# Kernel tuning notes

Measured on AMD Instinct MI355X. Metric: run time of the kernel, lower is better.

The kernel has to match this reference:

```python
"""One post-norm (DeepNorm) hybrid encoder layer with parallel head groups.

Inputs:
  x         (BATCH, SEQ, D_MODEL) float32  token states
  mem       (BATCH, N_MEM, D_MODEL) float32  fixed memory tokens
  positions (BATCH, SEQ) int32  absolute token positions (rotary)
  + per-layer parameters stacked on a leading DEPTH axis.
Output: (BATCH, SEQ, D_MODEL).

Layer: h <- LayerNorm(alpha*h + W_out concat_g[ RMSNorm_g(mixer_g) * SiLU(gate_g) ])
with head groups: A = bidirectional dilated sliding-window attention (3 dilation
patterns merged by softmax denominators, partial rotary), B = multi-head latent
attention (low-rank q / kv, decoupled rotary key), M = cross-attention into mem.
"""
import jax, jax.numpy as jnp
from jax import lax
import numpy as np

D_MODEL = 1024
BATCH = 16
SEQ = 2048
DEPTH = 1

D_MIX = 2 * D_MODEL
A_HEADS = 16
A_HEAD_DIM = 64
A_WIDTH = A_HEADS * A_HEAD_DIM
A_ROT_DIM = A_HEAD_DIM // 4
DILATED_PATTERNS = ((128, 1), (512, 4), (2048, 16))
MLA_HEADS = 8
MLA_Q_RANK = 256
MLA_KV_RANK = 128
MLA_NOPE_DIM = 64
MLA_ROPE_DIM = 32
MLA_V_DIM = 64
MLA_WIDTH = MLA_HEADS * MLA_V_DIM
N_MEM = 256
MEM_HEADS = 4
MEM_HEAD_DIM = 128
MEM_WIDTH = MEM_HEADS * MEM_HEAD_DIM

ROPE_THETA = 500000.0
Q_BLOCK = 128
NORM_EPS = 1e-5
NEG_INF = -1e30
DEEPNORM_ALPHA = (2 * DEPTH) ** 0.25
DEEPNORM_BETA = (8 * DEPTH) ** -0.25

IN_SPLITS = (A_WIDTH, A_WIDTH, A_WIDTH, A_WIDTH,
             MLA_Q_RANK, MLA_KV_RANK, MLA_ROPE_DIM, MLA_WIDTH,
             MEM_WIDTH, MEM_WIDTH)
D_IN = sum(IN_SPLITS)


def _layer_norm(x, g, b):
    xf = x.astype(jnp.float32)
    mu = jnp.mean(xf, axis=-1, keepdims=True)
    var = jnp.mean(jnp.square(xf - mu), axis=-1, keepdims=True)
    return ((xf - mu) * lax.rsqrt(var + NORM_EPS) * g.astype(jnp.float32) + b.astype(jnp.float32)).astype(x.dtype)


def _rms_norm(x, g, out_dtype):
    xf = x.astype(jnp.float32)
    ms = jnp.mean(jnp.square(xf), axis=-1, keepdims=True)
    return (xf * lax.rsqrt(ms + NORM_EPS) * g.astype(jnp.float32)).astype(out_dtype)


def _rope(x, pos):
    """Rotate-half rotary on all of x's last dim. x: (B,S,H,R), pos: (B,S)."""
    r = x.shape[-1]
    inv_freq = ROPE_THETA ** (-(jnp.arange(0, r, 2, dtype=jnp.float32) / r))
    ang = pos.astype(jnp.float32)[..., None] * inv_freq
    cos, sin = jnp.cos(ang)[:, :, None, :], jnp.sin(ang)[:, :, None, :]
    xf = x.astype(jnp.float32)
    x1, x2 = xf[..., : r // 2], xf[..., r // 2:]
    return jnp.concatenate([x1 * cos - x2 * sin, x2 * cos + x1 * sin], axis=-1).astype(x.dtype)


def _partial_rope(x, pos):
    return jnp.concatenate([_rope(x[..., :A_ROT_DIM], pos), x[..., A_ROT_DIM:]], axis=-1)


def _window_attn(q, k, v, n_side):
    """Centred sliding window (|offset| <= n_side) via banded blocks of n_side queries.
    q,k: (N,L,H,E), v: (N,L,H,Ev). Returns normalised output (N,L,H,Ev) and lse (N,L,H)."""
    n, length, h, e = q.shape
    blk = n_side
    nb = -(-length // blk)
    pad = nb * blk - length
    qb = jnp.pad(q, ((0, 0), (0, pad), (0, 0), (0, 0))).reshape(n, nb, blk, h, e).astype(jnp.float32)

    def bands(t):
        tb = jnp.pad(t, ((0, 0), (blk, pad + blk), (0, 0), (0, 0))).reshape(n, nb + 2, blk, h, t.shape[-1])
        return jnp.concatenate([tb[:, :-2], tb[:, 1:-1], tb[:, 2:]], axis=2).astype(jnp.float32)

    kb, vb = bands(k), bands(v)
    qpos = jnp.arange(nb)[:, None] * blk + jnp.arange(blk)[None, :]
    kpos = (jnp.arange(nb)[:, None] - 1) * blk + jnp.arange(3 * blk)[None, :]
    off = kpos[:, None, :] - qpos[:, :, None]
    valid = (jnp.abs(off) <= n_side) & (kpos[:, None, :] >= 0) & (kpos[:, None, :] < length)
    s = jnp.einsum('nbqhe,nbkhe->nbhqk', qb, kb) * (e ** -0.5)
    s = jnp.where(valid[None, :, None], s, NEG_INF)
    m = jnp.max(s, axis=-1, keepdims=True)
    p = jnp.exp(s - m)
    den = jnp.sum(p, axis=-1, keepdims=True)
    o = jnp.einsum('nbhqk,nbkhe->nbqhe', p / den, vb).reshape(n, nb * blk, h, vb.shape[-1])[:, :length]
    lse = (m + jnp.log(den))[..., 0]
    lse = lse.transpose(0, 1, 3, 2).reshape(n, nb * blk, h)[:, :length]
    return o, lse


def _dilated_attention(q, k, v):
    """LongNet-style mixture of dilations, bidirectional. q,k,v: (B,S,H,E)."""
    b, s, h, e = q.shape
    outs, lses = [], []
    for window, dil in DILATED_PATTERNS:
        n_side = window // (2 * dil)
        length = s // dil

        def to_sub(t):
            return t.reshape(b, length, dil, h, t.shape[-1]).transpose(0, 2, 1, 3, 4).reshape(b * dil, length, h, t.shape[-1])

        o, lse = _window_attn(to_sub(q), to_sub(k), to_sub(v), n_side)
        outs.append(o.reshape(b, dil, length, h, e).transpose(0, 2, 1, 3, 4).reshape(b, s, h, e))
        lses.append(lse.reshape(b, dil, length, h).transpose(0, 2, 1, 3).reshape(b, s, h))
    w = jax.nn.softmax(jnp.stack(lses, axis=0), axis=0)
    return jnp.einsum('gbsh,gbshe->bshe', w, jnp.stack(outs, axis=0))


def _mla_attention(q_nope, q_rope, k_nope, k_rope, v):
    """Dense bidirectional MLA, swept over query blocks.
    q_nope,k_nope: (B,S,H,Dn); q_rope: (B,S,H,Dr); k_rope: (B,S,Dr) shared; v: (B,S,H,Dv)."""
    b, s, h, _ = q_nope.shape
    scale = (MLA_NOPE_DIM + MLA_ROPE_DIM) ** -0.5
    nq = s // Q_BLOCK
    kn, kr, vf = k_nope.astype(jnp.float32), k_rope.astype(jnp.float32), v.astype(jnp.float32)

    def blocks(t):
        return t.reshape((b, nq, Q_BLOCK) + t.shape[2:]).swapaxes(0, 1)

    def one_block(args):
        qn, qr = args
        sc = (jnp.einsum('bqhe,bkhe->bhqk', qn.astype(jnp.float32), kn)
              + jnp.einsum('bqhr,bkr->bhqk', qr.astype(jnp.float32), kr)) * scale
        p = jax.nn.softmax(sc, axis=-1)
        return jnp.einsum('bhqk,bkhe->bqhe', p, vf)

    o = lax.map(one_block, (blocks(q_nope), blocks(q_rope)))
    return o.swapaxes(0, 1).reshape(b, s, h, v.shape[-1])


def _memory_attention(q, k, v):
    """q: (B,S,H,E); k,v: (B,M,H,E); no positions on memory."""
    sc = jnp.einsum('bshe,bmhe->bhsm', q.astype(jnp.float32), k.astype(jnp.float32)) * (q.shape[-1] ** -0.5)
    p = jax.nn.softmax(sc, axis=-1)
    return jnp.einsum('bhsm,bmhe->bshe', p, v.astype(jnp.float32))


def _hybrid_layer(h, pos, mem, w_in, g_cq, g_ckv, w_uq, w_ukv, w_mem_kv,
                  g_out_a, g_out_b, g_out_m, w_out, g_post, b_post):
    b, s, _ = h.shape
    dt = h.dtype
    idx = [int(i) for i in np.cumsum(IN_SPLITS)[:-1]]
    proj = h @ w_in
    a_q, a_k, a_v, a_g, c_q, c_kv, b_kr, b_g, m_q, m_g = jnp.split(proj, idx, axis=-1)

    hd = (b, s, A_HEADS, A_HEAD_DIM)
    y_a = _dilated_attention(_partial_rope(a_q.reshape(hd), pos),
                             _partial_rope(a_k.reshape(hd), pos),
                             a_v.reshape(hd)).reshape(b, s, A_WIDTH)

    q = (_rms_norm(c_q, g_cq, dt) @ w_uq).reshape(b, s, MLA_HEADS, MLA_NOPE_DIM + MLA_ROPE_DIM)
    q_nope, q_rope = q[..., :MLA_NOPE_DIM], _rope(q[..., MLA_NOPE_DIM:], pos)
    kv = (_rms_norm(c_kv, g_ckv, dt) @ w_ukv).reshape(b, s, MLA_HEADS, MLA_NOPE_DIM + MLA_V_DIM)
    k_nope, v = kv[..., :MLA_NOPE_DIM], kv[..., MLA_NOPE_DIM:]
    k_rope = _rope(b_kr[:, :, None, :], pos)[:, :, 0]
    y_b = _mla_attention(q_nope, q_rope, k_nope, k_rope, v).reshape(b, s, MLA_WIDTH)

    mkv = mem @ w_mem_kv
    mk = mkv[..., :MEM_WIDTH].reshape(b, -1, MEM_HEADS, MEM_HEAD_DIM)
    mv = mkv[..., MEM_WIDTH:].reshape(b, -1, MEM_HEADS, MEM_HEAD_DIM)
    y_m = _memory_attention(m_q.reshape(b, s, MEM_HEADS, MEM_HEAD_DIM), mk, mv).reshape(b, s, MEM_WIDTH)

    y = jnp.concatenate([_rms_norm(y_a, g_out_a, dt) * jax.nn.silu(a_g),
                         _rms_norm(y_b, g_out_b, dt) * jax.nn.silu(b_g),
                         _rms_norm(y_m, g_out_m, dt) * jax.nn.silu(m_g)], axis=-1)
    sub = y @ w_out
    return _layer_norm(DEEPNORM_ALPHA * h + sub, g_post, b_post)


def setup_inputs(seed: int = 0) -> dict:
    key = jax.random.key(seed)
    ks = jax.random.split(key, 20)
    f32 = jnp.float32

    def nrm(k, shape, fan_in, scale=1.0):
        return jax.random.normal(k, shape, f32) * (fan_in ** -0.5) * scale

    def gain(k, shape):
        return 1.0 + 0.02 * jax.random.normal(k, shape, f32)

    x = jax.random.normal(ks[0], (BATCH, SEQ, D_MODEL), f32)
    mem = jax.random.normal(ks[1], (BATCH, N_MEM, D_MODEL), f32)
    offsets = jax.random.randint(ks[2], (BATCH, 1), 0, 4096, dtype=jnp.int32)
    positions = offsets + jnp.arange(SEQ, dtype=jnp.int32)[None, :]
    return {
        "x": x,
        "mem": mem,
        "positions": positions,
        "g_emb": gain(ks[3], (D_MODEL,)),
        "b_emb": 0.02 * jax.random.normal(ks[4], (D_MODEL,), f32),
        "w_in": nrm(ks[5], (DEPTH, D_MODEL, D_IN), D_MODEL),
        "g_cq": gain(ks[6], (DEPTH, MLA_Q_RANK)),
        "g_ckv": gain(ks[7], (DEPTH, MLA_KV_RANK)),
        "w_uq": nrm(ks[8], (DEPTH, MLA_Q_RANK, MLA_HEADS * (MLA_NOPE_DIM + MLA_ROPE_DIM)), MLA_Q_RANK),
        "w_ukv": nrm(ks[9], (DEPTH, MLA_KV_RANK, MLA_HEADS * (MLA_NOPE_DIM + MLA_V_DIM)), MLA_KV_RANK),
        "w_mem_kv": nrm(ks[10], (DEPTH, D_MODEL, 2 * MEM_WIDTH), D_MODEL),
        "g_out_a": gain(ks[11], (DEPTH, A_WIDTH)),
        "g_out_b": gain(ks[12], (DEPTH, MLA_WIDTH)),
        "g_out_m": gain(ks[13], (DEPTH, MEM_WIDTH)),
        "w_out": nrm(ks[14], (DEPTH, D_MIX, D_MODEL), D_MIX, DEEPNORM_BETA),
        "g_post": gain(ks[15], (DEPTH, D_MODEL)),
        "b_post": 0.02 * jax.random.normal(ks[16], (DEPTH, D_MODEL), f32),
    }


def reference(x, mem, positions, g_emb, b_emb, w_in, g_cq, g_ckv, w_uq, w_ukv, w_mem_kv,
              g_out_a, g_out_b, g_out_m, w_out, g_post, b_post):
    h = _layer_norm(x, g_emb, b_emb)
    for l in range(DEPTH):
        h = _hybrid_layer(h, positions, mem, w_in[l], g_cq[l], g_ckv[l], w_uq[l], w_ukv[l], w_mem_kv[l],
                          g_out_a[l], g_out_b[l], g_out_m[l], w_out[l], g_post[l], b_post[l])
    return h
```

## Files before the change

kernel.hip:

```cpp
#include <hip/hip_runtime.h>
#include <hip/hip_cooperative_groups.h>
#include <cstdio>
#include <cstdint>
namespace cg = cooperative_groups;

#define LAS __attribute__((address_space(3)))
#define DI __device__ __forceinline__
typedef unsigned short bf16_t;
typedef short bf16x8 __attribute__((ext_vector_type(8)));
typedef short s16x4 __attribute__((ext_vector_type(4)));
typedef float f32x4 __attribute__((ext_vector_type(4)));
typedef float f32x2 __attribute__((ext_vector_type(2)));
typedef float f32x16 __attribute__((ext_vector_type(16)));
typedef unsigned u32x4 __attribute__((ext_vector_type(4)));
typedef unsigned u32x2 __attribute__((ext_vector_type(2)));
typedef __bf16 bf16x2_t __attribute__((ext_vector_type(2)));

constexpr int BATCH = 16, SEQ = 2048, DM = 1024, T = BATCH * SEQ, NMEM = 256;
constexpr int N1 = 6144;
constexpr int NP = 3072, WOFF = 3072;
constexpr int C_AG = 0, C_BG = 1024, C_MG = 1536, C_MQ = 2048, C_CQ = 2560, C_CKV = 2816, C_KR = 2944;
constexpr float EPS = 1e-5f;
constexpr float LOG2E = 1.4426950408889634f;
constexpr float ALPHA = 1.189207115002721f;
// ... 350 lines not shown
        LAS char* kb = lds + b * BUF; LAS char* vb = kb + KT;
#pragma unroll
        for (int i = 0; i < KI; ++i) { const int c = tid + i * NTHREADS; if (NKC % NTHREADS == 0 || c < NKC) { const int r = c / KCH, j = c % KCH; *(LAS u32x4*)(kb + r * KP + j * 16) = kreg[i]; } }
#pragma unroll
        for (int i = 0; i < VI; ++i) { const int c = tid + i * NTHREADS; if (NVC % NTHREADS == 0 || c < NVC) { const int r = c / VCH, j = c % VCH; *(LAS u32x4*)(vb + r * VP + j * 16) = vreg[i]; } }
    };
    f32x16 o[QT][NDT]; float mrun[QT], lrun[QT];
#pragma unroll
    for (int qt = 0; qt < QT; ++qt) { mrun[qt] = NEGBIG; lrun[qt] = 0.f;
#pragma unroll
        for (int d = 0; d < NDT; ++d)
#pragma unroll
            for (int i = 0; i < 16; ++i) o[qt][d][i] = 0.f; }
    const int i16 = lane & 15, tq = i16 >> 2, tp = i16 & 3, blk = (lane >> 4) & 1;
    const int voff = (4 * h + tq) * VP + (16 * blk + 4 * tp) * 2;
    const int NT = nkeys / 64;
    load_regs(0); store_lds(0);
#pragma unroll
    for (int qt = 0; qt < QT; ++qt)
#pragma unroll
        for (int s = 0; s < NKS; ++s) asm volatile("" : "+v"(qf[qt][s]));
    __syncthreads();
    for (int t = 0; t < NT; ++t) {
        if (t + 1 < NT) load_regs(t + 1);
        const LAS char* kb = lds + (t & 1) * BUF; const LAS char* vb = kb + KT;
#pragma unroll
        for (int sub = 0; sub < 2; ++sub) {
            f32x16 sc[QT];
#pragma unroll
            for (int qt = 0; qt < QT; ++qt)
#pragma unroll
                for (int i = 0; i < 16; ++i) sc[qt][i] = 0.f;
            __builtin_amdgcn_s_setprio(1);
#pragma unroll
            for (int s = 0; s < NKS; ++s) {
                const bf16x8 a0 = *(const LAS bf16x8*)(kb + (32 * sub + r32) * KP + (16 * s + 8 * h) * 2);
#pragma unroll
                for (int qt = 0; qt < QT; ++qt) sc[qt] = MFMA32(a0, qf[qt][s], sc[qt]);
            }
            __builtin_amdgcn_s_setprio(0);
            bf16x8 pb[QT][2];
#pragma unroll
            for (int qt = 0; qt < QT; ++qt) {
                float mx = max16(sc[qt]); mx = xhalf_max(mx);
                const float mnew = fmaxf(mrun[qt], mx);
                if (__builtin_amdgcn_ballot_w64(mnew > mrun[qt]) != 0ull) {
                    const float alpha = fast_exp2(mrun[qt] - mnew); lrun[qt] = lrun[qt] * alpha;
#pragma unroll
                    for (int d = 0; d < NDT; ++d) o[qt][d] = o[qt][d] * alpha;
                }
                mrun[qt] = mnew;
                float rs = 0.f;
#pragma unroll
                for (int i = 0; i < 16; ++i) { sc[qt][i] = fast_exp2(sc[qt][i] - mnew); rs += sc[qt][i]; }
                lrun[qt] = lrun[qt] + rs;
                pb[qt][0] = pack8(sc[qt], 0); pb[qt][1] = pack8(sc[qt], 1);
            }
#pragma unroll
            for (int ks = 0; ks < 2; ++ks) {
                const LAS char* vr = vb + voff + (32 * sub + 16 * ks) * VP;
#pragma unroll
                for (int d = 0; d < NDT; ++d) {
                    const s16x4 lo = vtr(vr + d * 64), hi = vtr(vr + 8 * VP + d * 64);
                    const bf16x8 va = __builtin_shufflevector(lo, hi, 0, 1, 2, 3, 4, 5, 6, 7);
#pragma unroll
                    for (int qt = 0; qt < QT; ++qt) o[qt][d] = MFMA32(va, pb[qt][ks], o[qt][d]);
                }
            }
        }
        if (t + 1 < NT) store_lds((t + 1) & 1);
        __syncthreads();
    }
#pragma unroll
    for (int qt = 0; qt < QT; ++qt) {
        const float ltot = lrun[qt] + __shfl_xor(lrun[qt], 32), inv = 1.0f / ltot;
        const int row0 = (w * QT + qt) * 32;
        epi_rows<DV>((LAS float*)(lds + w * (32 * (DV + 4) * 4)), o[qt], inv, gate_y + (size_t)row0 * gp, gp, ssq + (size_t)row0 * 32, lane);
    }
    __syncthreads();
}

constexpr int A_OSTP = 64;
DI int a_swz(int row, int chunk) { return ((chunk ^ row ^ (row >> 4)) & 15) * 4; }
constexpr int A_ML_OFF = 256 * A_OSTP * 4, A_VW_OFF = A_ML_OFF + 2048, A_VP = 144, A_VWB = 2 * 32 * A_VP;
struct AHead { const bf16_t* q; const bf16_t* k; const bf16_t* v; bf16_t* gate; };
struct APf { u32x4 kc[4], vc[4]; bf16x8 qf[4]; };
template <int DIL> DI void a_geom(int P0, int w, int r32, int& qpos, int& kb0) {
    if (DIL == 16) { const int cls = w + 8 * (r32 >> 4); qpos = P0 + cls + 16 * (r32 & 15); kb0 = 0; }
    else if (DIL == 4) { const int base = P0 + 128 * (w >> 2) + (w & 3); qpos = base + 4 * r32; kb0 = base - 256; }
    else { const int base = P0 + 32 * w; qpos = base + r32; kb0 = base - 64; }
}
template <int DIL> DI int a_kbase(int w, int kb0, int i) { if (DIL == 16) return (w + 8 * (i >> 2)) + 512 * (i & 3); else return kb0 + DIL * 32 * i; }
DI int a_clamp(int p) { return p < 0 ? 0 : (p > SEQ - 1 ? SEQ - 1 : p); }
template <int DIL> DI void a_issue_kv(APf& pf, const AHead& hp, int kb, int lane) {
    const int kbs = __builtin_amdgcn_readfirstlane(((unsigned)kb < (unsigned)SEQ) ? kb : 0);
    const char* sbk = (const char*)(hp.k + (size_t)kbs * 64); const char* sbv = (const char*)(hp.v + (size_t)kbs * 64);
#pragma unroll
    for (int j = 0; j < 4; ++j) { const int c = lane + 64 * j, r = c >> 3, ch = c & 7; const unsigned vo = (unsigned)(DIL * r * 64 + 8 * ch) * 2u;
        pf.kc[j] = *(const u32x4*)(sbk + vo); pf.vc[j] = *(const u32x4*)(sbv + vo); }
}
template <int DIL> DI void a_first_issue(APf& pf, const AHead& hp, int P0, int w, int lane) {
    const int r32 = lane & 31, h = lane >> 5; int qpos, kb0; a_geom<DIL>(P0, w, r32, qpos, kb0);
    const bf16_t* qr = hp.q + (size_t)qpos * 64 + 8 * h;
#pragma unroll
    for (int s = 0; s < 4; ++s) pf.qf[s] = *(const bf16x8*)(qr + 16 * s);
    a_issue_kv<DIL>(pf, hp, a_kbase<DIL>(w, kb0, 0), lane);
}
template <int DIL, int PASS, class NextFn>
DI void attnA_pass(LAS char* lds, const AHead& hp, float* ssq  , int P0, int w, int lane_, APf& pf, NextFn next_issue) {
    int lane = lane_; asm volatile("" : "+v"(lane));
    const int r32 = lane & 31, h = lane >> 5;
    int qpos, kb0; constexpr int NSUB = (DIL == 16) ? 8 : 5;
    a_geom<DIL>(P0, w, r32, qpos, kb0);
    const int qloc = qpos - P0;
    LAS float* ost = (LAS float*)lds; LAS float* ml = (LAS float*)(lds + A_ML_OFF); LAS char* vw = lds + A_VW_OFF + w * A_VWB;
    f32x16 o[2]; float mrun, lrun;
    if (PASS == 0) {
#pragma unroll
        for (int d = 0; d < 2; ++d)
#pragma unroll
            for (int i = 0; i < 16; ++i) o[d][i] = 0.f;
        mrun = NEGBIG; lrun = 0.f;
    } else {
#pragma unroll
        for (int d = 0; d < 2; ++d)
#pragma unroll
            for (int g = 0; g < 4; ++g) { const f32x4 t4 = *(const LAS f32x4*)(ost + qloc * A_OSTP + a_swz(qloc, 8 * d + 2 * g + h)); o[d][4 * g] = t4[0]; o[d][4 * g + 1] = t4[1]; o[d][4 * g + 2] = t4[2]; o[d][4 * g + 3] = t4[3]; }
        const f32x2 mlv = *(const LAS f32x2*)(ml + qloc * 2); mrun = mlv[0]; lrun = (h == 0) ? mlv[1] : 0.f;
    }
    auto kbase_of = [&](int i) -> int { return a_kbase<DIL>(w, kb0, i); };
    LAS char* kw = vw; LAS char* vw2 = vw + 32 * A_VP;
    auto issue = [&](int i) { a_issue_kv<DIL>(pf, hp, kbase_of(i), lane); };
    auto vstore = [&]() {
#pragma unroll
        for (int j = 0; j < 4; ++j) { const int c = lane + 64 * j, r = c >> 3, ch = c & 7; *(LAS u32x4*)(kw + r * A_VP + ch * 16) = pf.kc[j]; *(LAS u32x4*)(vw2 + r * A_VP + ch * 16) = pf.vc[j]; }
        asm volatile("" ::: "memory");
    };
    const int i16 = lane & 15, tq = i16 >> 2, tp = i16 & 3, blk = (lane >> 4) & 1;
    const int voff = (4 * h + tq) * A_VP + (16 * blk + 4 * tp) * 2;
    const int koff = r32 * A_VP + 16 * h;
    APf pb2;
    a_issue_kv<DIL>(pb2, hp, kbase_of(1), lane);
    auto vstoreB = [&]() {
#pragma unroll
        for (int j = 0; j < 4; ++j) { const int c = lane + 64 * j, r = c >> 3, ch = c & 7; *(LAS u32x4*)(kw + r * A_VP + ch * 16) = pb2.kc[j]; *(LAS u32x4*)(vw2 + r * A_VP + ch * 16) = pb2.vc[j]; }
        asm volatile("" ::: "memory");
    };
    bf16x8 qf[4];
#pragma unroll
    for (int s = 0; s < 4; ++s) qf[s] = pf.qf[s];
    auto compute = [&](int i) {
        const int kb = kbase_of(i);
        bool live;
        if (DIL == 16) { const int t0 = 32 * (i & 3), b16 = P0 >> 4; live = (t0 + 31 >= b16 - 64) && (t0 <= b16 + 79); }
        else live = (unsigned)kb < (unsigned)SEQ;
        if (live) {
        f32x16 st;
#pragma unroll
        for (int j = 0; j < 16; ++j) st[j] = 0.f;
#pragma unroll
        for (int s = 0; s < 4; ++s) { const bf16x8 ka = *(const LAS bf16x8*)(kw + koff + 32 * s); st = MFMA32(ka, qf[s], st); }
        if (DIL == 16) {
            const bool cm = ((i >> 2) == (r32 >> 4));
            const int jq = (P0 >> 4) + (r32 & 15);
            const int tt = cm ? (32 * (i & 3) + 4 * h - jq + 64) : 0x40000000;
#pragma unroll
            for (int j = 0; j < 16; ++j) st[j] = ((unsigned)(tt + ((j & 3) + 8 * (j >> 2))) <= 128u) ? st[j] : NEGBIG;
        } else if (i == 0) {
#pragma unroll
            for (int j = 0; j < 16; ++j) st[j] = (crow(j, h) >= r32) ? st[j] : NEGBIG;
        } else if (i == 4) {
#pragma unroll
            for (int j = 0; j < 16; ++j) st[j] = (crow(j, h) <= r32) ? st[j] : NEGBIG;
        }
        float mx = max16(st); mx = xhalf_max(mx);
        const float mnew = fmaxf(mrun, mx);
        if (__builtin_amdgcn_ballot_w64(mnew > mrun) != 0ull) { const float alpha = fast_exp2(mrun - mnew); lrun = lrun * alpha; o[0] = o[0] * alpha; o[1] = o[1] * alpha; }
        mrun = mnew;
        float rs = 0.f;
#pragma unroll
        for (int j = 0; j < 16; ++j) { st[j] = fast_exp2(st[j] - mnew); rs += st[j]; }
        lrun = lrun + rs;
#pragma unroll
        for (int ks = 0; ks < 2; ++ks) {
            const bf16x8 pb = pack8(st, ks);
            const LAS char* vr = vw2 + voff + (16 * ks) * A_VP;
#pragma unroll
            for (int d = 0; d < 2; ++d) {
                const s16x4 lo = vtr(vr + d * 64), hi = vtr(vr + 8 * A_VP + d * 64);
                const bf16x8 va = __builtin_shufflevector(lo, hi, 0, 1, 2, 3, 4, 5, 6, 7);
                o[d] = MFMA32(va, pb, o[d]);
            }
        }
        }
        asm volatile("" ::: "memory");
    };
    vstore();
#pragma unroll
    for (int s = 0; s < 4; ++s) asm volatile("" : "+v"(qf[s]));
    if (2 < NSUB) issue(2);
    compute(0);
#pragma unroll 1
    for (int i = 1; i < NSUB; i += 2) {
        vstoreB(); if (i + 2 < NSUB) a_issue_kv<DIL>(pb2, hp, kbase_of(i + 2), lane); compute(i);
        if (i + 1 < NSUB) { vstore(); if (i + 3 < NSUB) issue(i + 3); compute(i + 1); }
    }
    next_issue();
    if (PASS < 2) {
#pragma unroll
        for (int d = 0; d < 2; ++d)
#pragma unroll
            for (int g = 0; g < 4; ++g) *(LAS f32x4*)(ost + qloc * A_OSTP + a_swz(qloc, 8 * d + 2 * g + h)) = (f32x4){o[d][4 * g], o[d][4 * g + 1], o[d][4 * g + 2], o[d][4 * g + 3]};
        const float ltot = lrun + __shfl_xor(lrun, 32);
        if (h == 0) *(LAS f32x2*)(ml + qloc * 2) = (f32x2){mrun, ltot};
    } else {
        const float ltot = lrun + __shfl_xor(lrun, 32), inv = 1.0f / ltot;
        const int q0pos = qpos - r32;
        epi_rows<64>((LAS float*)vw, o, inv, hp.gate + (size_t)q0pos * NP, NP, ssq + (size_t)q0pos * 32, lane);
    }
}

DI int win_dst(int n, float& scale) {
    scale = 1.0f;
    if (n < 2048) { const int d = n & 63, base = n - d; if (n < 1024) scale = 0.125f * LOG2E; return base + (d < 16 ? ((d & 7) * 2 + (d >> 3)) : d); }
    if (n < 4096) return n;
    if (n < 4352) return WOFF + C_CQ + (n - 4096);
    if (n < 4480) return WOFF + C_CKV + (n - 4352);
    if (n < 4512) { const int d = n - 4480; return WOFF + C_KR + ((d & 15) * 2 + (d >> 4)); }
    if (n < 5024) return WOFF + C_BG + (n - 4512);
    if (n < 5536) { scale = 0.08838834764831845f * LOG2E; return WOFF + C_MQ + (n - 5024); }
    return WOFF + C_MG + (n - 5536);
}
template <int MODE>
DI void tr_item(const float* W, int K, int N, bf16_t* WT, const float* g0, const float* g1, const float* g2, LAS float* scr, int item, int lane) {
    const int nblk = N / 32, kb = item / nblk, nb = item % nblk, k0 = 64 * kb, n0 = 32 * nb;
    float wv[32];
#pragma unroll
    for (int i = 0; i < 32; ++i) { const int kk = 2 * i + (lane >> 5); wv[i] = W[(size_t)(k0 + kk) * N + n0 + (lane & 31)]; }
#pragma unroll
    for (int i = 0; i < 32; ++i) { const int kk = 2 * i + (lane >> 5); scr[kk * 33 + (lane & 31)] = wv[i]; }
    asm volatile("s_waitcnt lgkmcnt(0)" ::: "memory");
    const int c = lane & 7;
    float gk[8];
#pragma unroll
    for (int e = 0; e < 8; ++e) { const int k = k0 + 8 * c + e;
        if (MODE == 1 || MODE == 2) gk[e] = g0[k];
        else if (MODE == 4) gk[e] = (k < 1024) ? g0[k] : (k < 1536 ? g1[k - 1024] : g2[k - 1536]);
        else gk[e] = 1.0f; }
#pragma unroll
    for (int j = 0; j < 4; ++j) {
        const int nl = (lane >> 3) + 8 * j, n = n0 + nl; float sc = 1.0f; int dst = n;
        if (MODE == 0) dst = win_dst(n, sc);
        if (MODE == 1) { const int hd = n / 96, d = n % 96; sc = 0.10206207261596575f * LOG2E; if (d >= 64) { const int r = d - 64; dst = hd * 96 + 64 + ((r & 15) * 2 + (r >> 4)); } }
        const LAS float* s = scr + (8 * c) * 33 + nl;
        u32x4 o4; o4.x = cvtpk(s[0 * 33] * gk[0] * sc, s[1 * 33] * gk[1] * sc); o4.y = cvtpk(s[2 * 33] * gk[2] * sc, s[3 * 33] * gk[3] * sc);
        o4.z = cvtpk(s[4 * 33] * gk[4] * sc, s[5 * 33] * gk[5] * sc); o4.w = cvtpk(s[6 * 33] * gk[6] * sc, s[7 * 33] * gk[7] * sc);
        *(u32x4*)(WT + (size_t)dst * K + k0 + 8 * c) = o4;
    }
    asm volatile("s_waitcnt lgkmcnt(0)" ::: "memory");
}

__constant__ double INVF_A[8] = {1.0, 0.19390103887252767, 0.037597612875247145, 0.007290216193692821, 0.0014135804504232794, 0.00027409471785274054, 5.3147250536566735e-05, 1.0305307092165658e-05};
__constant__ double INVF_B[16] = {1.0, 0.44034195675670255, 0.19390103887252767, 0.08538276288621138, 0.037597612875247145, 0.016555806424970463, 0.007290216193692821, 0.0032101880639213203,
                                  0.0014135804504232794, 0.0006224587813827168, 0.00027409471785274054, 0.00012069540440475095, 5.3147250536566735e-05, 2.3402964294289857e-05, 1.0305307092165658e-05, 4.537859090181327e-06};


#define XB_TMO      128
#define XB_XCNT(j)  (256  + 64 * (j))
#define XB_XSUB(j)  (1280 + 64 * (j))
#define XB_XGEN(j)  (2304 + 64 * (j))
#define XB_TOP      3328
#define XB_TOPGEN   3392
#define XCD_BAR_WORDS 3456
#define XB_SPIN_CAP (1u << 18)
DI unsigned xb_ld(unsigned* p)              { return __hip_atomic_load(p, __ATOMIC_RELAXED, __HIP_MEMORY_SCOPE_AGENT); }
DI unsigned xb_add(unsigned* p, unsigned v) { return __hip_atomic_fetch_add(p, v, __ATOMIC_RELAXED, __HIP_MEMORY_SCOPE_AGENT); }
DI unsigned xb_xcc_id() { return (unsigned)__builtin_amdgcn_s_getreg((3 << 11) | 20) & 0xFu; }
#define XB_SPIN(cond, bar) do { unsigned _sp = 0; while (cond) { __builtin_amdgcn_s_sleep(1); \
    if ((++_sp & 255u) == 0u) { if (xb_ld(&(bar)[XB_TMO])) break; if (_sp > XB_SPIN_CAP) { atomicAdd(&(bar)[XB_TMO], 1u); break; } } } } while (0)
struct XcdBarrier { unsigned* bar; unsigned x; volatile LAS unsigned* st; };
DI XcdBarrier xcd_barrier_post(unsigned* bar, volatile LAS unsigned* st) {
    XcdBarrier b; b.bar = bar; b.x = xb_xcc_id(); b.st = st;
    if (threadIdx.x == 0) (void)xb_add(&bar[XB_XCNT(b.x)], 1u);
    return b;
}
DI void xcd_barrier_complete(unsigned* bar, unsigned x, unsigned& nloc, unsigned& nx) {
    const unsigned G = gridDim.x * gridDim.y * gridDim.z;
    unsigned sum, cnt, mine, sp = 0u;
    for (;;) {
        sum = 0u; cnt = 0u; mine = 0u;
#pragma unroll
        for (unsigned j = 0; j < 16; ++j) { const unsigned c = xb_ld(&bar[XB_XCNT(j)]); sum += c; cnt += (c > 0u) ? 1u : 0u; mine = (j == x) ? c : mine; }
        if (sum == G) break;
        __builtin_amdgcn_s_sleep(1);
        if ((++sp & 255u) == 0u) { if (xb_ld(&bar[XB_TMO])) break; if (sp > XB_SPIN_CAP) { atomicAdd(&bar[XB_TMO], 1u); break; } }
// ... 67 lines not shown
        LAS float* scr = (LAS float*)(lds + wave * 16384);
        constexpr int I_IN = (1024 / 64) * (6048 / 32), I_UQ = (256 / 64) * (768 / 32), I_UKV = (128 / 64) * (1024 / 32), I_MEM = (1024 / 64) * (1024 / 32), I_OUT = (2048 / 64) * (1024 / 32);
        constexpr int NITEMS = I_IN + I_UQ + I_UKV + I_MEM + I_OUT;
        for (int it = gw; it < NITEMS; it += NGW) {
            int r = it;
            if (r < I_IN) { tr_item<0>(a.w_in, 1024, 6048, WIN, nullptr, nullptr, nullptr, scr, r, lane); continue; } r -= I_IN;
            if (r < I_UQ) { tr_item<1>(a.w_uq, 256, 768, WUQ, a.g_cq, nullptr, nullptr, scr, r, lane); continue; } r -= I_UQ;
            if (r < I_UKV) { tr_item<2>(a.w_ukv, 128, 1024, WUKV, a.g_ckv, nullptr, nullptr, scr, r, lane); continue; } r -= I_UKV;
            if (r < I_MEM) { tr_item<3>(a.w_mem_kv, 1024, 1024, WMEM, nullptr, nullptr, nullptr, scr, r, lane); continue; } r -= I_MEM;
            tr_item<4>(a.w_out, 2048, 1024, WOUT, a.g_out_a, a.g_out_b, a.g_out_m, scr, r, lane);
        }
        for (int i = bx * NTHREADS + tid; i < 96 * 1024 / 8; i += G * NTHREADS) *(u32x4*)(WIN + (size_t)6048 * 1024 + (size_t)i * 8) = (u32x4){0u, 0u, 0u, 0u};
        {
            f32x4 gg[4], bb[4];
#pragma unroll
            for (int j = 0; j < 4; ++j) { gg[j] = *((const f32x4*)a.g_emb + lane + 64 * j); bb[j] = *((const f32x4*)a.b_emb + lane + 64 * j); }
            f32x4 nx[4];
            if (gw < T) {
#pragma unroll
                for (int j = 0; j < 4; ++j) nx[j] = *((const f32x4*)(a.x + (size_t)gw * DM) + lane + 64 * j);
            }
            for (int m = gw; m < T; m += NGW) {
                f32x4 v[4]; float s = 0.f;
#pragma unroll
                for (int j = 0; j < 4; ++j) { v[j] = nx[j]; s += (v[j][0] + v[j][1]) + (v[j][2] + v[j][3]); }
                if (m + NGW < T) {
#pragma unroll
                    for (int j = 0; j < 4; ++j) nx[j] = *((const f32x4*)(a.x + (size_t)(m + NGW) * DM) + lane + 64 * j);
                }
                const float mean = wave_sum(s) * (1.f / DM); float s2 = 0.f;
#pragma unroll
                for (int j = 0; j < 4; ++j) { v[j] = v[j] - mean; s2 += (v[j][0] * v[j][0] + v[j][1] * v[j][1]) + (v[j][2] * v[j][2] + v[j][3] * v[j][3]); }
                const float rstd = 1.0f / sqrtf(wave_sum(s2) * (1.f / DM) + EPS);
                if (lane == 0) *(f32x2*)(XSTAT + (size_t)m * 2) = (f32x2){mean, rstd};
#pragma unroll
                for (int j = 0; j < 4; ++j) {
                    const f32x4 y = v[j] * rstd * gg[j] + bb[j];
                    u32x2 o2; o2.x = cvtpk(y[0], y[1]); o2.y = cvtpk(y[2], y[3]);
                    *((u32x2*)(H + (size_t)m * DM) + lane + 64 * j) = o2;
                }
            }
        }
        for (int m = gw; m < BATCH * NMEM; m += NGW) {
#pragma unroll
            for (int j = 0; j < 4; ++j) { const f32x4 y = *((const f32x4*)(a.mem + (size_t)m * DM) + lane + 64 * j); u32x2 o2; o2.x = cvtpk(y[0], y[1]); o2.y = cvtpk(y[2], y[3]); *((u32x2*)(MEMB + (size_t)m * DM) + lane + 64 * j) = o2; }
        }
        for (int i = bx * NTHREADS + tid; i < T * 24; i += G * NTHREADS) {
            const int t = i / 24, j = i % 24;
            const double p = (double)a.pos[t];
            const double ang = p * (j < 8 ? INVF_A[j] : INVF_B[j - 8]);
            double rev = ang * 0.15915494309189535; rev = rev - floor(rev);
            const float fr = (float)rev;
            const float cs = __builtin_amdgcn_cosf(fr), sn = __builtin_amdgcn_sinf(fr);
            float* d = (j < 8) ? (ROPEA + (size_t)t * 16 + 2 * j) : (ROPEB + (size_t)t * 32 + 2 * (j - 8));
            *(f32x2*)d = (f32x2){cs, sn};
        }
    }
    SEAM(0);
#ifdef EXTRA_SYNC
    for (int e = 0; e < EXTRA_SYNC; ++e) grid.sync();
#endif

    if (IN(1)) for (int rep = 0; rep < REPS(1); ++rep) { if (rep) grid.sync();
        pg8::Gemm g{H, WIN, DM, DM, DM}; pg8::StaticOrder S; S.init(T, N1, G, bx);
        EpiProj E{PROJ, QHB, KRB, ROPEA, ROPEB, SSQQ, SSQKV};
        pg8::gemm_phase<EpiProj, false>(lds, g, S, E);
    }
    SEAM(1);

    if (IN(2)) for (int rep = 0; rep < REPS(2); ++rep) { if (rep) grid.sync();
#ifndef P2_MASK
#define P2_MASK 7
#endif
        const int G3 = (G * 3) / 4, Gm = G - G3; const bool tail = (bx >= G3);
        if (P2_MASK & 1) { pg8::Gemm g{PROJ + C_CQ, WUQ, NP, 256, 256}; pg8::StaticOrder S; S.init(T, 768, G3, tail ? -1 : bx); EpiQ E{QB, ROPEB, SSQQ}; pg8::gemm_phase<EpiQ, false>(lds, g, S, E); }
        if (P2_MASK & 2) { pg8::Gemm g{PROJ + C_CKV, WUKV, NP, 128, 128}; pg8::StaticOrder S; S.init(T, 1024, tail ? Gm : G3, tail ? bx - G3 : bx);
            const int nkv = (T / 256) * 4; if (tail) S.window(nkv - Gm, nkv); else S.window(0, nkv - Gm);
            EpiKV E{KVB, SSQKV}; pg8::gemm_phase<EpiKV, false>(lds, g, S, E); }
        if (P2_MASK & 4) { pg8::Gemm g{MEMB, WMEM, DM, DM, DM}; pg8::StaticOrder S; S.init(BATCH * NMEM, 1024, Gm, tail ? bx - G3 : -1); EpiPlain E{MKV, 1024}; pg8::gemm_phase<EpiPlain, false>(lds, g, S, E); }
    }
    SEAM(2);

    if (IN(3)) {
        constexpr int U_B = BATCH * 8 * 4, U_A = BATCH * 16 * 8, U_M = BATCH * 4 * 8;
        const bool xcdmap = (G % 8 == 0);
        auto unit_of = [&](int it_) -> int {
            if (xcdmap) { const int L = it_ * (G >> 3) + (bx >> 3), g = (L >> 3) * 8 + (bx & 7); return (g >= (U_B + U_A + U_M) / 8) ? -1 : g * 8 + (L & 7); }
            const int u_ = bx + it_ * G; return (u_ >= U_B + U_A + U_M) ? -1 : u_;
        };
        for (int it = 0;; ++it) {
            const int u = unit_of(it); if (u < 0) break;
#ifndef ATT_MASK
#define ATT_MASK 7
#endif
            if (u < U_B) { if (ATT_MASK & 1) {
                const int b = u / 32, hd = (u >> 2) & 7, qb = u & 3; const size_t r0 = (size_t)b * SEQ, rq = r0 + qb * 512;
                const size_t hb = ((size_t)(b * 8 + hd) * SEQ) * 128;
                attn_dense_unit<96, 64, 64, 2>((LAS char*)lds, QB + rq * 768 + hd * 96, 768, KVB + hb, 128, KRB + r0 * 32, 32,
                                            KVB + hb + 64, 128, SEQ, PROJ + rq * NP + C_BG + hd * 64, NP, SSQY + rq * 32 + 16 + hd);
            } } else if (u < U_B + U_A) { if (ATT_MASK & 2) {
                APf pf;
                auto mk_head = [&](int v_) -> AHead { const int b_ = v_ / 128, hd_ = (v_ >> 3) & 15; const size_t hb = ((size_t)(b_ * 16 + hd_) * SEQ) * 64, tq = (size_t)T * 1024;
                    return AHead{QHB + hb, QHB + tq + hb, QHB + 2 * tq + hb, PROJ + (size_t)b_ * SEQ * NP + C_AG + hd_ * 64}; };
                { const int v = u - U_B; const AHead h0 = mk_head(v); a_first_issue<16>(pf, h0, (v & 7) * 256, wave, lane); }
                for (;;) {
                    const int ucur = unit_of(it);
                    const int v = ucur - U_B, b = v / 128, hd = (v >> 3) & 15, blk = v & 7; const int P0 = blk * 256;
                    const AHead hp = mk_head(v);
                    float* ssqa = SSQY + (size_t)b * SEQ * 32 + hd;
                    attnA_pass<16, 0>((LAS char*)lds, hp, ssqa, P0, wave, lane, pf, [&]() { a_first_issue<4>(pf, hp, P0, wave, lane); }); __syncthreads();
                    attnA_pass<4, 1>((LAS char*)lds, hp, ssqa, P0, wave, lane, pf, [&]() { a_first_issue<1>(pf, hp, P0, wave, lane); }); __syncthreads();
                    const int u2 = unit_of(it + 1); const bool nextA = (u2 >= U_B && u2 < U_B + U_A);
                    const int v2 = nextA ? u2 - U_B : v; const AHead hp2 = mk_head(v2); const int P02 = (v2 & 7) * 256;
                    attnA_pass<1, 2>((LAS char*)lds, hp, ssqa, P0, wave, lane, pf, [&]() { if (nextA) a_first_issue<16>(pf, hp2, P02, wave, lane); });
                    __syncthreads();
                    if (!nextA) break;
                    ++it;
                }
            } } else { if (ATT_MASK & 4) {
                const int v = u - U_B - U_A, b = v / 32, hd = (v >> 3) & 3, qb = v & 7; const size_t rq = (size_t)b * SEQ + qb * 256, rm = (size_t)b * NMEM;
                attn_dense_unit<128, 128, 128, 1>((LAS char*)lds, PROJ + rq * NP + C_MQ + hd * 128, NP, MKV + rm * 1024 + hd * 128, 1024, MKV, 1024,
                                               MKV + rm * 1024 + 512 + hd * 128, 1024, NMEM, PROJ + rq * NP + C_MG + hd * 128, NP, SSQY + rq * 32 + 24 + hd);
            } }
        }
    }
    SEAM(3);

    if (IN(4)) for (int rep = 0; rep < REPS(4); ++rep) { if (rep) grid.sync();
        pg8::Gemm g{PROJ + C_AG, WOUT, NP, 2048, 2048}; pg8::StaticOrder S; S.init(T, DM, G, bx);
        LAS f32x4* rtab = (LAS f32x4*)(lds + pg8::STAGE_BYTES);
        for (int i = 0; i < 2; ++i) { Unit u;
            if (S.next(i, u) && tid < 256) {
                const float* sp = SSQY + ((size_t)u.pm * 256 + tid) * 32;
                float sa = 0.f, sb = 0.f, sm = 0.f;
#pragma unroll
                for (int j = 0; j < 4; ++j) { const f32x4 t4 = *(const f32x4*)(sp + 4 * j); sa += (t4[0] + t4[1]) + (t4[2] + t4[3]); }
#pragma unroll
                for (int j = 4; j < 6; ++j) { const f32x4 t4 = *(const f32x4*)(sp + 4 * j); sb += (t4[0] + t4[1]) + (t4[2] + t4[3]); }
                { const f32x4 t4 = *(const f32x4*)(sp + 24); sm = (t4[0] + t4[1]) + (t4[2] + t4[3]); }
                const float ra = __builtin_amdgcn_rsqf(sa * (1.0f / 1024.0f) + EPS), rb = __builtin_amdgcn_rsqf(sb * (1.0f / 512.0f) + EPS), rm = __builtin_amdgcn_rsqf(sm * (1.0f / 512.0f) + EPS);
                rtab[i * 256 + tid] = (f32x4){ra / rb, rb / rm, rm, 0.f};
            } }
        __syncthreads();
        EpiOut E{QHB, H, PSTAT, rtab};
        pg8::gemm_phase<EpiOut, true>(lds, g, S, E);
    }
    SEAM(4);

    if (IN(5)) {
        f32x4 gg[4], bb[4];
#pragma unroll
        for (int j = 0; j < 4; ++j) { gg[j] = *((const f32x4*)a.g_post + lane + 64 * j); bb[j] = *((const f32x4*)a.b_post + lane + 64 * j); }
        u32x2 npk[4]; f32x2 np = {0.f, 0.f};
        if (gw < T) {
            if (lane < 16) np = *(const f32x2*)(PSTAT + ((size_t)gw * 16 + lane) * 2);
#pragma unroll
            for (int j = 0; j < 4; ++j) npk[j] = *((const u32x2*)(QHB + (size_t)gw * DM) + lane + 64 * j);
        }
        for (int m = gw; m < T; m += NGW) {
            float s = np[0], q = np[1];
            u32x2 pk[4];
#pragma unroll
            for (int j = 0; j < 4; ++j) pk[j] = npk[j];
            if (m + NGW < T) {
                np = (f32x2){0.f, 0.f};
                if (lane < 16) np = *(const f32x2*)(PSTAT + ((size_t)(m + NGW) * 16 + lane) * 2);
#pragma unroll
                for (int j = 0; j < 4; ++j) npk[j] = *((const u32x2*)(QHB + (size_t)(m + NGW) * DM) + lane + 64 * j);
            }
            s = wave_sum(s); q = wave_sum(q);
            const float mean = s * (1.f / DM), var = fmaxf(q * (1.f / DM) - mean * mean, 0.f), rstd = 1.0f / sqrtf(var + EPS);
            f32x4* orow = (f32x4*)(a.out + (size_t)m * DM) + lane;
#pragma unroll
            for (int j = 0; j < 4; ++j) {
                const f32x4 v = {__builtin_bit_cast(float, pk[j].x << 16), __builtin_bit_cast(float, pk[j].x & 0xffff0000u), __builtin_bit_cast(float, pk[j].y << 16), __builtin_bit_cast(float, pk[j].y & 0xffff0000u)};
                orow[64 * j] = (v - mean) * rstd * gg[j] + bb[j];
            }
        }
    }
#undef IN
#undef SEAM
}

extern "C" void kernel_launch(void* const* d_in, const int* in_sizes, int n_in, void* d_out, int out_size, void* d_ws, size_t ws_size, hipStream_t stream) {
    static int grid_blocks = 0;
    if (grid_blocks == 0) {
        int dev = 0, cus = 0, per_cu = 0;
        hipGetDevice(&dev);
        hipDeviceGetAttribute(&cus, hipDeviceAttributeMultiprocessorCount, dev);
        hipFuncSetAttribute((const void*)fwd_mega, hipFuncAttributeMaxDynamicSharedMemorySize, LDS_BYTES);
        hipOccupancyMaxActiveBlocksPerMultiprocessor(&per_cu, (const void*)fwd_mega, NTHREADS, LDS_BYTES);
        if (per_cu < 1) { fprintf(stderr, "kernel_launch: occupancy query reports %d blocks/CU\n", per_cu); per_cu = 1; }
        if (per_cu > 1) per_cu = 1;
        grid_blocks = cus * per_cu;
        if (ws_size < WS_END) { fprintf(stderr, "kernel_launch: workspace too small (%zu < %zu)\n", ws_size, (size_t)WS_END); }
    }
    (void)hipMemsetAsync((unsigned char*)d_ws + WS_BAR, 0, XCD_BAR_WORDS * 4, stream);
// ... 10 lines not shown
```

Measured before the change: 1.265 ms.

## Double A-group attention unit to 512 queries and store partial state in bf16

Each A-head work unit now covers 512 query positions instead of 256. Every wave runs each dilation pass twice (wave and wave+8), which halves the number of A units and removes the cross-class masking in the dilation-16 geometry. The partial output accumulator kept in LDS between dilation passes is now packed to bf16 instead of fp32, so a 512-row staging buffer fits in LDS. This trades precision of the intermediate merge and longer sequential work per unit for fewer units, less redundant K/V loading and simpler masks.

```diff
diff --git a/kernel.hip b/kernel.hip
--- a/kernel.hip
+++ b/kernel.hip
@@ -456,15 +456,16 @@
 
 constexpr int A_OSTP = 64;
 DI int a_swz(int row, int chunk) { return ((chunk ^ row ^ (row >> 4)) & 15) * 4; }
-constexpr int A_ML_OFF = 256 * A_OSTP * 4, A_VW_OFF = A_ML_OFF + 2048, A_VP = 144, A_VWB = 2 * 32 * A_VP;
+constexpr int A_VP = 144, A_VWB = 2 * 32 * A_VP, A_VW_OFF = 0, A_ST_OFF = 8 * A_VWB, A_ML_OFF = A_ST_OFF + 512 * 128;
+DI int st_swz(int row, int chunk) { return ((chunk ^ row ^ (row >> 4)) & 15) * 8; }
 struct AHead { const bf16_t* q; const bf16_t* k; const bf16_t* v; bf16_t* gate; };
 struct APf { u32x4 kc[4], vc[4]; bf16x8 qf[4]; };
 template <int DIL> DI void a_geom(int P0, int w, int r32, int& qpos, int& kb0) {
-    if (DIL == 16) { const int cls = w + 8 * (r32 >> 4); qpos = P0 + cls + 16 * (r32 & 15); kb0 = 0; }
+    if (DIL == 16) { qpos = P0 + w + 16 * r32; kb0 = w; }
     else if (DIL == 4) { const int base = P0 + 128 * (w >> 2) + (w & 3); qpos = base + 4 * r32; kb0 = base - 256; }
     else { const int base = P0 + 32 * w; qpos = base + r32; kb0 = base - 64; }
 }
-template <int DIL> DI int a_kbase(int w, int kb0, int i) { if (DIL == 16) return (w + 8 * (i >> 2)) + 512 * (i & 3); else return kb0 + DIL * 32 * i; }
+template <int DIL> DI int a_kbase(int w, int kb0, int i) { return kb0 + DIL * 32 * i; }
 DI int a_clamp(int p) { return p < 0 ? 0 : (p > SEQ - 1 ? SEQ - 1 : p); }
 template <int DIL> DI void a_issue_kv(APf& pf, const AHead& hp, int kb, int lane) {
     const int kbs = __builtin_amdgcn_readfirstlane(((unsigned)kb < (unsigned)SEQ) ? kb : 0);
@@ -484,10 +485,10 @@
 DI void attnA_pass(LAS char* lds, const AHead& hp, float* ssq  , int P0, int w, int lane_, APf& pf, NextFn next_issue) {
     int lane = lane_; asm volatile("" : "+v"(lane));
     const int r32 = lane & 31, h = lane >> 5;
-    int qpos, kb0; constexpr int NSUB = (DIL == 16) ? 8 : 5;
+    int qpos, kb0; constexpr int NSUB = (DIL == 16) ? 4 : 5;
     a_geom<DIL>(P0, w, r32, qpos, kb0);
     const int qloc = qpos - P0;
-    LAS float* ost = (LAS float*)lds; LAS float* ml = (LAS float*)(lds + A_ML_OFF); LAS char* vw = lds + A_VW_OFF + w * A_VWB;
+    LAS char* stt = lds + A_ST_OFF; LAS float* ml = (LAS float*)(lds + A_ML_OFF); LAS char* vw = lds + A_VW_OFF + (w & 7) * A_VWB;
     f32x16 o[2]; float mrun, lrun;
     if (PASS == 0) {
 #pragma unroll
@@ -499,7 +500,8 @@
 #pragma unroll
         for (int d = 0; d < 2; ++d)
 #pragma unroll
-            for (int g = 0; g < 4; ++g) { const f32x4 t4 = *(const LAS f32x4*)(ost + qloc * A_OSTP + a_swz(qloc, 8 * d + 2 * g + h)); o[d][4 * g] = t4[0]; o[d][4 * g + 1] = t4[1]; o[d][4 * g + 2] = t4[2]; o[d][4 * g + 3] = t4[3]; }
+            for (int g = 0; g < 4; ++g) { const u32x2 t2 = *(const LAS u32x2*)(stt + qloc * 128 + st_swz(qloc, 8 * d + 2 * g + h));
+                o[d][4 * g] = __builtin_bit_cast(float, t2.x << 16); o[d][4 * g + 1] = __builtin_bit_cast(float, t2.x & 0xffff0000u); o[d][4 * g + 2] = __builtin_bit_cast(float, t2.y << 16); o[d][4 * g + 3] = __builtin_bit_cast(float, t2.y & 0xffff0000u); }
         const f32x2 mlv = *(const LAS f32x2*)(ml + qloc * 2); mrun = mlv[0]; lrun = (h == 0) ? mlv[1] : 0.f;
     }
     auto kbase_of = [&](int i) -> int { return a_kbase<DIL>(w, kb0, i); };
@@ -526,7 +528,7 @@
     auto compute = [&](int i) {
         const int kb = kbase_of(i);
         bool live;
-        if (DIL == 16) { const int t0 = 32 * (i & 3), b16 = P0 >> 4; live = (t0 + 31 >= b16 - 64) && (t0 <= b16 + 79); }
+        if (DIL == 16) { const int t0 = 32 * i, q0 = P0 >> 4; live = (t0 + 31 >= q0 - 64) && (t0 <= q0 + 95); }
         else live = (unsigned)kb < (unsigned)SEQ;
         if (live) {
         f32x16 st;
@@ -535,9 +537,8 @@
 #pragma unroll
         for (int s = 0; s < 4; ++s) { const bf16x8 ka = *(const LAS bf16x8*)(kw + koff + 32 * s); st = MFMA32(ka, qf[s], st); }
         if (DIL == 16) {
-            const bool cm = ((i >> 2) == (r32 >> 4));
-            const int jq = (P0 >> 4) + (r32 & 15);
-            const int tt = cm ? (32 * (i & 3) + 4 * h - jq + 64) : 0x40000000;
+            const int jq = (P0 >> 4) + r32;
+            const int tt = 32 * i + 4 * h - jq + 64;
 #pragma unroll
             for (int j = 0; j < 16; ++j) st[j] = ((unsigned)(tt + ((j & 3) + 8 * (j >> 2))) <= 128u) ? st[j] : NEGBIG;
         } else if (i == 0) {
@@ -584,7 +585,7 @@
 #pragma unroll
         for (int d = 0; d < 2; ++d)
 #pragma unroll
-            for (int g = 0; g < 4; ++g) *(LAS f32x4*)(ost + qloc * A_OSTP + a_swz(qloc, 8 * d + 2 * g + h)) = (f32x4){o[d][4 * g], o[d][4 * g + 1], o[d][4 * g + 2], o[d][4 * g + 3]};
+            for (int g = 0; g < 4; ++g) { u32x2 ow; ow.x = cvtpk(o[d][4 * g], o[d][4 * g + 1]); ow.y = cvtpk(o[d][4 * g + 2], o[d][4 * g + 3]); *(LAS u32x2*)(stt + qloc * 128 + st_swz(qloc, 8 * d + 2 * g + h)) = ow; }
         const float ltot = lrun + __shfl_xor(lrun, 32);
         if (h == 0) *(LAS f32x2*)(ml + qloc * 2) = (f32x2){mrun, ltot};
     } else {
@@ -818,7 +819,7 @@
     SEAM(2);
 
     if (IN(3)) {
-        constexpr int U_B = BATCH * 8 * 4, U_A = BATCH * 16 * 8, U_M = BATCH * 4 * 8;
+        constexpr int U_B = BATCH * 8 * 4, U_A = BATCH * 16 * 4, U_M = BATCH * 4 * 8;
         const bool xcdmap = (G % 8 == 0);
         auto unit_of = [&](int it_) -> int {
             if (xcdmap) { const int L = it_ * (G >> 3) + (bx >> 3), g = (L >> 3) * 8 + (bx & 7); return (g >= (U_B + U_A + U_M) / 8) ? -1 : g * 8 + (L & 7); }
@@ -836,19 +837,23 @@
                                             KVB + hb + 64, 128, SEQ, PROJ + rq * NP + C_BG + hd * 64, NP, SSQY + rq * 32 + 16 + hd);
             } } else if (u < U_B + U_A) { if (ATT_MASK & 2) {
                 APf pf;
-                auto mk_head = [&](int v_) -> AHead { const int b_ = v_ / 128, hd_ = (v_ >> 3) & 15; const size_t hb = ((size_t)(b_ * 16 + hd_) * SEQ) * 64, tq = (size_t)T * 1024;
+                auto mk_head = [&](int v_) -> AHead { const int b_ = v_ / 64, hd_ = (v_ >> 2) & 15; const size_t hb = ((size_t)(b_ * 16 + hd_) * SEQ) * 64, tq = (size_t)T * 1024;
                     return AHead{QHB + hb, QHB + tq + hb, QHB + 2 * tq + hb, PROJ + (size_t)b_ * SEQ * NP + C_AG + hd_ * 64}; };
-                { const int v = u - U_B; const AHead h0 = mk_head(v); a_first_issue<16>(pf, h0, (v & 7) * 256, wave, lane); }
+                { const int v = u - U_B; const AHead h0 = mk_head(v); a_first_issue<16>(pf, h0, (v & 3) * 512, wave, lane); }
                 for (;;) {
                     const int ucur = unit_of(it);
-                    const int v = ucur - U_B, b = v / 128, hd = (v >> 3) & 15, blk = v & 7; const int P0 = blk * 256;
+                    const int v = ucur - U_B, b = v / 64, hd = (v >> 2) & 15, blk = v & 3; const int P0 = blk * 512;
                     const AHead hp = mk_head(v);
                     float* ssqa = SSQY + (size_t)b * SEQ * 32 + hd;
-                    attnA_pass<16, 0>((LAS char*)lds, hp, ssqa, P0, wave, lane, pf, [&]() { a_first_issue<4>(pf, hp, P0, wave, lane); }); __syncthreads();
-                    attnA_pass<4, 1>((LAS char*)lds, hp, ssqa, P0, wave, lane, pf, [&]() { a_first_issue<1>(pf, hp, P0, wave, lane); }); __syncthreads();
+                    const int w1 = wave + 8;
+                    attnA_pass<16, 0>((LAS char*)lds, hp, ssqa, P0, wave, lane, pf, [&]() { a_first_issue<16>(pf, hp, P0, w1, lane); });
+                    attnA_pass<16, 0>((LAS char*)lds, hp, ssqa, P0, w1, lane, pf, [&]() { a_first_issue<4>(pf, hp, P0, wave, lane); }); __syncthreads();
+                    attnA_pass<4, 1>((LAS char*)lds, hp, ssqa, P0, wave, lane, pf, [&]() { a_first_issue<4>(pf, hp, P0, w1, lane); });
+                    attnA_pass<4, 1>((LAS char*)lds, hp, ssqa, P0, w1, lane, pf, [&]() { a_first_issue<1>(pf, hp, P0, wave, lane); }); __syncthreads();
                     const int u2 = unit_of(it + 1); const bool nextA = (u2 >= U_B && u2 < U_B + U_A);
-                    const int v2 = nextA ? u2 - U_B : v; const AHead hp2 = mk_head(v2); const int P02 = (v2 & 7) * 256;
-                    attnA_pass<1, 2>((LAS char*)lds, hp, ssqa, P0, wave, lane, pf, [&]() { if (nextA) a_first_issue<16>(pf, hp2, P02, wave, lane); });
+                    const int v2 = nextA ? u2 - U_B : v; const AHead hp2 = mk_head(v2); const int P02 = (v2 & 3) * 512;
+                    attnA_pass<1, 2>((LAS char*)lds, hp, ssqa, P0, wave, lane, pf, [&]() { a_first_issue<1>(pf, hp, P0, w1, lane); });
+                    attnA_pass<1, 2>((LAS char*)lds, hp, ssqa, P0, w1, lane, pf, [&]() { if (nextA) a_first_issue<16>(pf, hp2, P02, wave, lane); });
                     __syncthreads();
                     if (!nextA) break;
                     ++it;
```

After: 1.239 ms. 2.0% less time.
